# Kernel tuning notes

Hardware: AMD Instinct MI355X
Metric: run time of the kernel (lower is better)

The kernel has to match this reference:

```python
"""Two-layer interleaved hybrid backbone block for a diffusion / flow-matching generator over latent tokens.

Inputs:
  x      (BATCH, SEQ, D_MODEL)      noisy latent tokens (flattened grid, row = t // GRID_W, col = t % GRID_W)
  c      (BATCH, D_MODEL)           per-sample conditioning vector (timestep + pooled condition)
  ctx    (BATCH, CTX_LEN, D_MODEL)  context tokens (un-noised prefix of the same trunk)
  c_ctx  (D_MODEL,)                 learned constant modulation vector for context tokens
  plus all learned parameters (stacked per layer / per mixer type).
Output:
  (BATCH, SEQ, D_MODEL) latent stream after DEPTH layers.

Layer i uses token mixer (i mod 2): 0 = windowed GQA with per-head sink logit (banded 128-blocks),
1 = differential attention (swept over 128-query blocks). Every layer is followed by a squared-ReLU MLP.
Post-normalisation with DeepNorm: x <- LayerNorm(alpha * x + gate * sublayer(modulate(x))).
"""
import math
import jax, jax.numpy as jnp
from jax import lax

D_MODEL = 1024
BATCH = 16
SEQ = 2048
DEPTH = 2

GRID_W = 64
CTX_LEN = 256
N_MIXERS = 2
BLOCK = 128
WINDOW = 128
HEAD_DIM = 64
A_HEADS = D_MODEL // HEAD_DIM
A_KV_HEADS = max(1, A_HEADS // 8)
B_HEADS = D_MODEL // (2 * HEAD_DIM)
D_FF = 4 * D_MODEL
N_MOD = 6
ROPE_BASE = 10000.0
LN_EPS = 1e-5
SUBLN_EPS = 1e-5
NEG_INF = -1e30
DEEPNORM_ALPHA = (2 * DEPTH) ** 0.25
DEEPNORM_BETA = (8 * DEPTH) ** -0.25
N_A_LAYERS = (DEPTH + 1) // 2
N_B_LAYERS = DEPTH // 2


def layer_norm(x, g, b):
    x32 = x.astype(jnp.float32)
    mu = jnp.mean(x32, axis=-1, keepdims=True)
    var = jnp.mean(jnp.square(x32 - mu), axis=-1, keepdims=True)
    return ((x32 - mu) * lax.rsqrt(var + LN_EPS) * g + b).astype(x.dtype)


def axial_rope_tables(L):
    rows = L // GRID_W
    row = jnp.repeat(jnp.arange(rows, dtype=jnp.float32), GRID_W)
    col = jnp.tile(jnp.arange(GRID_W, dtype=jnp.float32), rows)
    n_freq = HEAD_DIM // 4
    inv = ROPE_BASE ** (-jnp.arange(n_freq, dtype=jnp.float32) / n_freq)
    ang = jnp.concatenate([row[:, None] * inv, col[:, None] * inv], axis=-1)
    return jnp.cos(ang), jnp.sin(ang)


def apply_rope(x, cos, sin):
    L = x.shape[1]
    shp = (1, L) + (1,) * (x.ndim - 3) + (HEAD_DIM // 2,)
    cs = cos.reshape(shp).astype(x.dtype)
    sn = sin.reshape(shp).astype(x.dtype)
    x1, x2 = jnp.split(x, 2, axis=-1)
    return jnp.concatenate([x1 * cs - x2 * sn, x1 * sn + x2 * cs], axis=-1)


def softmax_with_sink(s, sink):
    m = jnp.maximum(jnp.max(s, axis=-1, keepdims=True), sink)
    p = jnp.exp(s - m)
    return p / (jnp.sum(p, axis=-1, keepdims=True) + jnp.exp(sink - m))


def window_gqa(hx, hc, wq, wk, wv, wo, sink, cos, sin, need_ctx):
    B, L, _ = hx.shape
    C = hc.shape[1]
    G = A_HEADS // A_KV_HEADS
    nb = L // BLOCK
    scale = HEAD_DIM ** -0.5
    q = apply_rope((hx @ wq).reshape(B, L, A_KV_HEADS, G, HEAD_DIM), cos, sin)
    k = apply_rope((hx @ wk).reshape(B, L, A_KV_HEADS, HEAD_DIM), cos, sin)
    v = (hx @ wv).reshape(B, L, A_KV_HEADS, HEAD_DIM)
    kc = (hc @ wk).reshape(B, C, A_KV_HEADS, HEAD_DIM)
    vc = (hc @ wv).reshape(B, C, A_KV_HEADS, HEAD_DIM)
    sink_f = sink.astype(jnp.float32).reshape(A_KV_HEADS, G, 1, 1)
    pad = ((0, 0), (BLOCK, BLOCK), (0, 0), (0, 0))
    kp = jnp.pad(k, pad)
    vp = jnp.pad(v, pad)
    qb = jnp.moveaxis(q.reshape(B, nb, BLOCK, A_KV_HEADS, G, HEAD_DIM), 1, 0)
    qi = jnp.arange(BLOCK)[:, None]
    kj = jnp.arange(3 * BLOCK)[None, :]
    rel = qi + BLOCK - kj

    def block_fn(args):
        n, qblk = args
        kblk = lax.dynamic_slice_in_dim(kp, n * BLOCK, 3 * BLOCK, axis=1)
        vblk = lax.dynamic_slice_in_dim(vp, n * BLOCK, 3 * BLOCK, axis=1)
        kpos = n * BLOCK - BLOCK + kj
        valid = (jnp.abs(rel) <= WINDOW) & (kpos >= 0) & (kpos < L)
        s_lat = jnp.einsum('bqhgd,bkhd->bhgqk', qblk, kblk).astype(jnp.float32) * scale
        s_lat = jnp.where(valid, s_lat, NEG_INF)
        s_ctx = jnp.einsum('bqhgd,bchd->bhgqc', qblk, kc).astype(jnp.float32) * scale
        p = softmax_with_sink(jnp.concatenate([s_lat, s_ctx], axis=-1), sink_f).astype(v.dtype)
        o = jnp.einsum('bhgqk,bkhd->bqhgd', p[..., :3 * BLOCK], vblk)
        return o + jnp.einsum('bhgqc,bchd->bqhgd', p[..., 3 * BLOCK:], vc)

    ob = lax.map(block_fn, (jnp.arange(nb), qb))
    out_x = jnp.moveaxis(ob, 0, 1).reshape(B, L, A_HEADS * HEAD_DIM) @ wo
    out_c = None
    if need_ctx:
        qc = (hc @ wq).reshape(B, C, A_KV_HEADS, G, HEAD_DIM)
        s = jnp.einsum('bqhgd,bkhd->bhgqk', qc, kc).astype(jnp.float32) * scale
        p = softmax_with_sink(s, sink_f).astype(vc.dtype)
        out_c = jnp.einsum('bhgqk,bkhd->bqhgd', p, vc).reshape(B, C, A_HEADS * HEAD_DIM) @ wo
    return out_x, out_c


def diff_attention(hx, hc, wq, wk, wv, wo, lq1, lk1, lq2, lk2, subln_g, lam_init, cos, sin, need_ctx):
    B, L, _ = hx.shape
    C = hc.shape[1]
    H, d = B_HEADS, HEAD_DIM
    nb = L // BLOCK
    scale = d ** -0.5
    q = apply_rope((hx @ wq).reshape(B, L, H, 2, d), cos, sin)
    k = apply_rope((hx @ wk).reshape(B, L, H, 2, d), cos, sin)
    v = (hx @ wv).reshape(B, L, H, 2 * d)
    kc = (hc @ wk).reshape(B, C, H, 2, d)
    vc = (hc @ wv).reshape(B, C, H, 2 * d)
    lam = (jnp.exp(jnp.sum((lq1 * lk1).astype(jnp.float32)))
           - jnp.exp(jnp.sum((lq2 * lk2).astype(jnp.float32))) + lam_init)
    k_all = jnp.concatenate([k, kc], axis=1)
    v_all = jnp.concatenate([v, vc], axis=1)

    def diff_weights(qblk, keys):
        s = jnp.einsum('bqhtd,bkhtd->bhtqk', qblk, keys).astype(jnp.float32) * scale
        p = jax.nn.softmax(s, axis=-1)
        return p[:, :, 0] - lam * p[:, :, 1]

    def block_fn(qblk):
        a = diff_weights(qblk, k_all).astype(v.dtype)
        return jnp.einsum('bhqk,bkhe->bqhe', a, v_all)

    qb = jnp.moveaxis(q.reshape(B, nb, BLOCK, H, 2, d), 1, 0)
    ob = lax.map(block_fn, qb)
    ox = jnp.moveaxis(ob, 0, 1).reshape(B, L, H, 2 * d)

    def head_out(o):
        n = o.shape[1]
        o32 = o.astype(jnp.float32)
        o32 = o32 * lax.rsqrt(jnp.mean(jnp.square(o32), axis=-1, keepdims=True) + SUBLN_EPS)
        o32 = o32 * subln_g * (1.0 - lam_init)
        return o32.astype(o.dtype).reshape(B, n, H * 2 * d) @ wo

    out_x = head_out(ox)
    out_c = None
    if need_ctx:
        qc = (hc @ wq).reshape(B, C, H, 2, d)
        a = diff_weights(qc, kc).astype(vc.dtype)
        out_c = head_out(jnp.einsum('bhqk,bkhe->bqhe', a, vc))
    return out_x, out_c


def sqrelu_mlp(h, w1, w2):
    return jnp.square(jax.nn.relu(h @ w1)) @ w2


def setup_inputs(seed: int = 0) -> dict:
    key = jax.random.key(seed)
    ks = jax.random.split(key, 32)
    D = D_MODEL
    f32 = jnp.float32

    def nrm(k, shape, fan_in, gain=1.0):
        return jax.random.normal(k, shape, f32) * (gain * fan_in ** -0.5)

    def small(k, shape, s):
        return jax.random.normal(k, shape, f32) * s

    return {
        'x': jax.random.normal(ks[0], (BATCH, SEQ, D), f32),
        'c': jax.random.normal(ks[1], (BATCH, D), f32),
        'ctx': jax.random.normal(ks[2], (BATCH, CTX_LEN, D), f32),
        'c_ctx': jax.random.normal(ks[3], (D,), f32),
        'w_ada': nrm(ks[4], (DEPTH, D, N_MOD * D), D, 0.5),
        'b_ada': small(ks[5], (DEPTH, N_MOD * D), 0.02),
        'ln1_g': 1.0 + small(ks[6], (DEPTH, D), 0.05),
        'ln1_b': small(ks[7], (DEPTH, D), 0.02),
        'ln2_g': 1.0 + small(ks[8], (DEPTH, D), 0.05),
        'ln2_b': small(ks[9], (DEPTH, D), 0.02),
        'a_wq': nrm(ks[10], (N_A_LAYERS, D, A_HEADS * HEAD_DIM), D),
        'a_wk': nrm(ks[11], (N_A_LAYERS, D, A_KV_HEADS * HEAD_DIM), D),
        'a_wv': nrm(ks[12], (N_A_LAYERS, D, A_KV_HEADS * HEAD_DIM), D),
        'a_wo': nrm(ks[13], (N_A_LAYERS, A_HEADS * HEAD_DIM, D), A_HEADS * HEAD_DIM, DEEPNORM_BETA),
        'a_sink': small(ks[14], (N_A_LAYERS, A_HEADS), 1.0),
        'b_wq': nrm(ks[15], (N_B_LAYERS, D, B_HEADS * 2 * HEAD_DIM), D),
        'b_wk': nrm(ks[16], (N_B_LAYERS, D, B_HEADS * 2 * HEAD_DIM), D),
        'b_wv': nrm(ks[17], (N_B_LAYERS, D, B_HEADS * 2 * HEAD_DIM), D),
        'b_wo': nrm(ks[18], (N_B_LAYERS, B_HEADS * 2 * HEAD_DIM, D), B_HEADS * 2 * HEAD_DIM, DEEPNORM_BETA),
        'b_lq1': small(ks[19], (N_B_LAYERS, HEAD_DIM), 0.1),
        'b_lk1': small(ks[20], (N_B_LAYERS, HEAD_DIM), 0.1),
        'b_lq2': small(ks[21], (N_B_LAYERS, HEAD_DIM), 0.1),
        'b_lk2': small(ks[22], (N_B_LAYERS, HEAD_DIM), 0.1),
        'b_subln_g': 1.0 + small(ks[23], (N_B_LAYERS, 2 * HEAD_DIM), 0.05),
        'mlp_w1': nrm(ks[24], (DEPTH, D, D_FF), D),
        'mlp_w2': nrm(ks[25], (DEPTH, D_FF, D), D_FF, DEEPNORM_BETA),
    }


def reference(x, c, ctx, c_ctx, w_ada, b_ada, ln1_g, ln1_b, ln2_g, ln2_b,
              a_wq, a_wk, a_wv, a_wo, a_sink,
              b_wq, b_wk, b_wv, b_wo, b_lq1, b_lk1, b_lq2, b_lk2, b_subln_g,
              mlp_w1, mlp_w2):
    L = x.shape[1]
    cos, sin = axial_rope_tables(L)
    alpha = DEEPNORM_ALPHA
    for i in range(DEPTH):
        need_ctx = i < DEPTH - 1
        mod_x = jax.nn.silu(c) @ w_ada[i] + b_ada[i]
        mod_c = jax.nn.silu(c_ctx) @ w_ada[i] + b_ada[i]
        sh1, sc1, g1, sh2, sc2, g2 = jnp.split(mod_x[:, None, :], N_MOD, axis=-1)
        csh1, csc1, cg1, csh2, csc2, cg2 = jnp.split(mod_c, N_MOD, axis=-1)
        hx = x * (1.0 + sc1) + sh1
        hc = ctx * (1.0 + csc1) + csh1
        j = i // N_MIXERS
        if i % N_MIXERS == 0:
            ax, ac = window_gqa(hx, hc, a_wq[j], a_wk[j], a_wv[j], a_wo[j], a_sink[j], cos, sin, need_ctx)
        else:
            lam_init = 0.8 - 0.6 * math.exp(-0.3 * i)
            ax, ac = diff_attention(hx, hc, b_wq[j], b_wk[j], b_wv[j], b_wo[j],
                                    b_lq1[j], b_lk1[j], b_lq2[j], b_lk2[j], b_subln_g[j],
                                    lam_init, cos, sin, need_ctx)
        x = layer_norm(alpha * x + g1 * ax, ln1_g[i], ln1_b[i])
        fx = sqrelu_mlp(x * (1.0 + sc2) + sh2, mlp_w1[i], mlp_w2[i])
        x = layer_norm(alpha * x + g2 * fx, ln2_g[i], ln2_b[i])
        if need_ctx:
            ctx = layer_norm(alpha * ctx + cg1 * ac, ln1_g[i], ln1_b[i])
            fc = sqrelu_mlp(ctx * (1.0 + csc2) + csh2, mlp_w1[i], mlp_w2[i])
            ctx = layer_norm(alpha * ctx + cg2 * fc, ln2_g[i], ln2_b[i])
    return x
```

## Files before the change

### kernel.hip

```cpp
#include <hip/hip_runtime.h>
#include <hip/hip_cooperative_groups.h>
#include <cstdio>
#include <cstdint>
namespace cg = cooperative_groups;

constexpr int NB = 16, SEQ = 2048, CTXL = 256, DM = 1024, FF = 4096;
constexpr int ML = NB * SEQ, MC = NB * CTXL, MT = ML + MC;
constexpr int NMODC = 6 * DM;
constexpr float LOG2E = 1.4426950408889634f;
constexpr float DN_ALPHA = 1.4142135623730951f;
constexpr float LAM_INIT = 0.35550906759096926f;

namespace pg8 {
#define PG8_LAS __attribute__((address_space(3)))
typedef unsigned short bf16_t;
typedef short bf16x8 __attribute__((ext_vector_type(8)));
typedef float f32x4 __attribute__((ext_vector_type(4)));
typedef unsigned u32x4 __attribute__((ext_vector_type(4)));
constexpr int BM = 256, BK = 64, HALF = 128, HTB = HALF * BK * 2  , STAGE_BYTES = 8 * HTB, NXCD = 8, WGM = 8;

__host__ __device__ __forceinline__ int lds_byte(int r, int c) { const int st = (r >> 4) * 2 + (c >> 5), rr = r & 15, cc = c & 31, ob = rr * 64 + cc * 2; return st * 1024 + (ob ^ (((ob >> 9) & 1) << 5)); }
__host__ __device__ __forceinline__ void stage_rc(int b, int& R, int& C) { const int st = b / 1024, sb = b % 1024, swz = sb ^ (((sb >> 9) & 1) << 5); R = (st >> 1) * 16 + swz / 64; C = (st & 1) * 32 + (swz % 64) / 2; }
__host__ __device__ __forceinline__ int perm32(int rho) { const int n = rho >> 4, i = rho & 15; return 8 * (i >> 2) + 4 * n + (i & 3); }

struct Unit { int pm, pn; };
struct Gemm { const bf16_t* A; const bf16_t* Bt; int M, N, K; };

struct StaticOrder {
    int nM, nN, nwg, G, c;
    __host__ __device__ void init(int M, int N, int G_, int c_) { nM = M / BM; nN = N / BM; nwg = nM * nN; G = G_; c = c_; }
    __host__ __device__ bool next(int i, Unit& u) const {
        const long L = (long)i * G + c; if (L >= nwg) return false;
        int wgid = (int)L; { const int q = nwg / NXCD, r = nwg % NXCD, xcd = wgid % NXCD, off = wgid / NXCD; wgid = (xcd < r ? xcd * (q + 1) : r * (q + 1) + (xcd - r) * q) + off; }
        const int nig = WGM * nN, gid = wgid / nig, fm = gid * WGM, gsz = (nM - fm) < WGM ? (nM - fm) : WGM;
        u.pm = fm + ((wgid % nig) % gsz); u.pn = (wgid % nig) / gsz; return true;
    }
    __device__ __forceinline__ void a_ready(const Unit&) const {}
    __device__ __forceinline__ void done(const Unit&) const {}
};

__device__ __forceinline__ unsigned cvt_pk_bf16(float lo, float hi) { unsigned r; asm volatile("v_cvt_pk_bf16_f32 %0, %1, %2" : "=v"(r) : "v"(lo), "v"(hi)); return r; }
typedef float f32x2 __attribute__((ext_vector_type(2)));
typedef unsigned u32x2 __attribute__((ext_vector_type(2)));
struct EpiQKV {
    static constexpr bool PERM = true, AFTER_DRAIN = false;
    bf16_t *Q, *Kb, *Vb; int KW; float qscale;
    __device__ __forceinline__ void operator()(const f32x4 (&acc)[2][2][4][2], const Unit& u, int wr, int wc, int fr, int fq) const {
        const int row0 = u.pm * BM + wr * 64 + fr;
        const bool latent = (u.pm * BM) < ML;
        float invf[4];
#pragma unroll
        for (int e = 0; e < 4; ++e) invf[e] = __builtin_amdgcn_exp2f(-(float)(4 * fq + e) * (13.287712379549449f / 16.0f));
#pragma unroll
        for (int bj = 0; bj < 2; ++bj) {
            const int ctile = u.pn * BM + bj * HALF;
            bf16_t* dst; int ld, cbase; bool rope; float sc;
            if (ctile < DM) { dst = Q; ld = DM; cbase = ctile; rope = true; sc = qscale; }
            else if (ctile < DM + KW) { dst = Kb; ld = KW; cbase = ctile - DM; rope = true; sc = 1.f; }
            else { dst = Vb; ld = KW; cbase = ctile - DM - KW; rope = false; sc = 1.f; }
            rope = rope && latent;
            const int col0 = cbase + wc * 32 + 8 * fq;
#pragma unroll
            for (int ai = 0; ai < 2; ++ai)
#pragma unroll
                for (int m = 0; m < 4; ++m) {
                    const int row = row0 + ai * HALF + m * 16;
                    f32x4 v0 = acc[ai][bj][m][0], v1 = acc[ai][bj][m][1];
                    if (rope) {
                        const int t = row & (SEQ - 1);
                        const float pos = (float)((wc & 1) ? (t & 63) : (t >> 6));
                        f32x4 o0, o1;
#pragma unroll
                        for (int e = 0; e < 4; ++e) { const float ang = pos * invf[e]; const float cs = __cosf(ang), sn = __sinf(ang);
                            o0[e] = v0[e] * cs - v1[e] * sn; o1[e] = v0[e] * sn + v1[e] * cs; }
                        v0 = o0; v1 = o1;
                    }
                    v0 = v0 * sc; v1 = v1 * sc;
                    u32x4 w; w.x = cvt_pk_bf16(v0[0], v0[1]); w.y = cvt_pk_bf16(v0[2], v0[3]); w.z = cvt_pk_bf16(v1[0], v1[1]); w.w = cvt_pk_bf16(v1[2], v1[3]);
                    *(u32x4*)(dst + (size_t)row * ld + col0) = w;
                }
        }
    }
};
struct EpiRelu2 {
    static constexpr bool PERM = true, AFTER_DRAIN = false;
    bf16_t* O; int ldc;
    __device__ __forceinline__ void operator()(const f32x4 (&acc)[2][2][4][2], const Unit& u, int wr, int wc, int fr, int fq) const {
        const int row0 = u.pm * BM + wr * 64 + fr, col0 = u.pn * BM + wc * 32 + 8 * fq;
#pragma unroll
        for (int ai = 0; ai < 2; ++ai)
#pragma unroll
            for (int m = 0; m < 4; ++m) { bf16_t* rowp = O + (size_t)(row0 + ai * HALF + m * 16) * ldc + col0;
#pragma unroll
                for (int bj = 0; bj < 2; ++bj) { f32x4 v0 = acc[ai][bj][m][0], v1 = acc[ai][bj][m][1];
#pragma unroll
                    for (int e = 0; e < 4; ++e) { const float a = fmaxf(v0[e], 0.f), b = fmaxf(v1[e], 0.f); v0[e] = a * a; v1[e] = b * b; }
                    u32x4 w; w.x = cvt_pk_bf16(v0[0], v0[1]); w.y = cvt_pk_bf16(v0[2], v0[3]); w.z = cvt_pk_bf16(v1[0], v1[1]); w.w = cvt_pk_bf16(v1[2], v1[3]);
                    *(u32x4*)(rowp + bj * HALF) = w; } }
    }
};
struct EpiResid {
    static constexpr bool PERM = false, AFTER_DRAIN = false;
    const float *xl, *xc; float *yl, *yc; const float* gate;
    __device__ __forceinline__ void operator()(const f32x4 (&acc)[2][2][4][2], const Unit& u, int wr, int wc, int fr, int fq) const {
        const int prow = u.pm * BM;
        const bool latent = prow < ML;
        const float* xin = latent ? xl + (size_t)prow * DM : xc + (size_t)(prow - ML) * DM;
        float* yout = latent ? yl + (size_t)prow * DM : yc + (size_t)(prow - ML) * DM;
        const float* gp = gate + (size_t)(latent ? (prow >> 11) : 16) * NMODC;
        const int col0 = u.pn * BM + wc * 32 + 4 * fq;
        f32x4 gv[2][2];
#pragma unroll
        for (int bj = 0; bj < 2; ++bj)
#pragma unroll
            for (int n = 0; n < 2; ++n) gv[bj][n] = *(const f32x4*)(gp + col0 + bj * HALF + n * 16);
#pragma unroll
        for (int ai = 0; ai < 2; ++ai)
#pragma unroll
            for (int m = 0; m < 4; ++m) { const size_t off = (size_t)(wr * 64 + fr + ai * HALF + m * 16) * DM + col0;
#pragma unroll
                for (int bj = 0; bj < 2; ++bj)
#pragma unroll
                    for (int n = 0; n < 2; ++n) { const f32x4 xv = *(const f32x4*)(xin + off + bj * HALF + n * 16);
                        *(f32x4*)(yout + off + bj * HALF + n * 16) = xv * DN_ALPHA + gv[bj][n] * acc[ai][bj][m][n]; } }
    }
};


template <class Epi, class Sched, bool ALIGN_EPI = false, bool SP2 = false>
__device__ __forceinline__ void gemm_phase(PG8_LAS unsigned char* lds, const Gemm g, const Sched& S, const Epi& E) {
    int tid_ = threadIdx.x; asm volatile("" : "+v"(tid_));
    const int tid = tid_, wid = __builtin_amdgcn_readfirstlane(tid >> 6), lane = tid & 63, wr = wid >> 2, wc = wid & 3, fr = lane & 15, fq = lane >> 4;
    const int K = g.K, nt = K / BK;
    unsigned voffA[2], voffB[2];
#pragma unroll
    for (int i = 0; i < 2; ++i) { int R, C; stage_rc(tid * 16 + i * 8192, R, C); const int Rb = Epi::PERM ? ((R & ~31) + perm32(R & 31)) : R;
        voffA[i] = (unsigned)(R * K + C) * 2u; voffB[i] = (unsigned)(Rb * K + C) * 2u; }
    const size_t kstep = (size_t)(BK * 2);
    const size_t hstep = (size_t)HALF * K * 2;
    const size_t tstep = 2 * hstep;
    const unsigned ldsw = (unsigned)wid * 1024u;
    const int aoff = lds_byte(wr * 64 + fr, fq * 8), boff = lds_byte(wc * 32 + fr, fq * 8);
#define PG8_SA(b, h) (((b) * 2 + (h)) * HTB)
#define PG8_SB(b, h) ((4 + (b) * 2 + (h)) * HTB)
#define PG8_STAGE(bufoff, gbase, voff) do { _Pragma("unroll") for (int _i = 0; _i < 2; ++_i) \
        __builtin_amdgcn_global_load_lds((const unsigned*)((const char*)(gbase) + (voff)[_i]), (PG8_LAS unsigned*)(lds + (bufoff) + ldsw + _i * 8192), 16, 0, 0); } while (0)
#define PG8_LDA(dst, b, h) do { _Pragma("unroll") for (int m = 0; m < 4; ++m) _Pragma("unroll") for (int k = 0; k < 2; ++k) dst[m][k] = *(const PG8_LAS bf16x8*)(lds + PG8_SA(b, h) + aoff + m * 2048 + k * 1024); } while (0)
#define PG8_LDB(dst, b, h) do { _Pragma("unroll") for (int n = 0; n < 2; ++n) _Pragma("unroll") for (int k = 0; k < 2; ++k) dst[n][k] = *(const PG8_LAS bf16x8*)(lds + PG8_SB(b, h) + boff + n * 2048 + k * 1024); } while (0)
#define PG8_MMA(ai, bj, At, Bt) do { __builtin_amdgcn_s_setprio(1); _Pragma("unroll") for (int m = 0; m < 4; ++m) _Pragma("unroll") for (int n = 0; n < 2; ++n) _Pragma("unroll") for (int k = 0; k < 2; ++k) \
        acc[ai][bj][m][n] = __builtin_amdgcn_mfma_f32_16x16x32_bf16(Bt[n][k], At[m][k], acc[ai][bj][m][n], 0, 0, 0); __builtin_amdgcn_s_setprio(0); } while (0)
#define PG8_WAIT_V(n) asm volatile("s_waitcnt vmcnt(" #n ")" ::: "memory")
#define PG8_WAIT_L(n) asm volatile("s_waitcnt lgkmcnt(" #n ")" ::: "memory")
#define PG8_BAR __builtin_amdgcn_s_barrier()
#define PG8_SCHED __builtin_amdgcn_sched_barrier(0)
    Unit cur, nxt; int ui = 0;
    if (!S.next(0, cur)) return;
    f32x4 acc[2][2][4][2];
#pragma unroll
    for (int a = 0; a < 2; ++a)
#pragma unroll
        for (int b = 0; b < 2; ++b)
#pragma unroll
            for (int m = 0; m < 4; ++m)
#pragma unroll
                for (int n = 0; n < 2; ++n) acc[a][b][m][n] = (f32x4){0.f, 0.f, 0.f, 0.f};
    bf16x8 At[4][2], B0[2][2], B1[2][2];
    const char* cA = (const char*)g.A + (size_t)cur.pm * tstep; const char* cB = (const char*)g.Bt + (size_t)cur.pn * tstep;
    S.a_ready(cur);
    if constexpr (SP2) {
        PG8_STAGE(PG8_SB(0, 0), cB, voffB); PG8_STAGE(PG8_SB(0, 1), cB + hstep, voffB); PG8_STAGE(PG8_SA(0, 0), cA, voffA); PG8_STAGE(PG8_SA(0, 1), cA + hstep, voffA);
        if (wr == 1) PG8_BAR;
        PG8_WAIT_V(2); PG8_BAR;
        PG8_STAGE(PG8_SB(1, 0), cB + kstep, voffB); PG8_STAGE(PG8_SA(1, 0), cA + kstep, voffA); PG8_STAGE(PG8_SB(1, 1), cB + hstep + kstep, voffB);
        PG8_WAIT_V(6); PG8_BAR;
    } else {
        PG8_STAGE(PG8_SB(0, 0), cB, voffB); PG8_STAGE(PG8_SA(0, 0), cA, voffA); PG8_STAGE(PG8_SB(0, 1), cB + hstep, voffB); PG8_STAGE(PG8_SA(0, 1), cA + hstep, voffA);
        if (wr == 1) PG8_BAR;
        PG8_WAIT_V(4); PG8_BAR;
        PG8_STAGE(PG8_SB(1, 0), cB + kstep, voffB); PG8_STAGE(PG8_SA(1, 0), cA + kstep, voffA); PG8_STAGE(PG8_SB(1, 1), cB + hstep + kstep, voffB);
        PG8_WAIT_V(6); PG8_BAR;
    }
    for (;;) {
        const bool has_next = S.next(ui + 1, nxt);
        const char* nA = has_next ? (const char*)g.A + (size_t)nxt.pm * tstep : cA; const char* nB = has_next ? (const char*)g.Bt + (size_t)nxt.pn * tstep : cB;
        for (int t = 0; t < nt; t += 2) {
            const bool last = (t == nt - 2);
            const char* a1 = cA + (size_t)(t + 1) * kstep;
            const char* a2 = last ? nA : cA + (size_t)(t + 2) * kstep; const char* b2 = last ? nB : cB + (size_t)(t + 2) * kstep;
// ... 161 lines not shown
__device__ __forceinline__ float half_sum(float m) { auto rr = __builtin_amdgcn_permlane32_swap(__float_as_uint(m), __float_as_uint(m), false, false); return __uint_as_float(rr[0]) + __uint_as_float(rr[1]); }
__device__ __forceinline__ s16x4 vtr(LAS const unsigned char* p) { typedef short v4i16_t __attribute__((ext_vector_type(4))); return __builtin_bit_cast(s16x4, __builtin_amdgcn_ds_read_tr16_b64_v4i16((LAS v4i16_t*)p)); }

__device__ __forceinline__ void phase_mods(const Params& P, LAS unsigned char* lds) {
    int tid_ = threadIdx.x; asm volatile("" : "+v"(tid_));
    const int tid = tid_, lane = tid & 63, wave = __builtin_amdgcn_readfirstlane(tid >> 6);
    float* mod = (float*)(P.ws + WS_MOD);
    if (blockIdx.x == gridDim.x - 1 && tid == 0) {
        float s1 = 0.f, s2 = 0.f;
        for (int i = 0; i < 64; ++i) { s1 += P.in[19][i] * P.in[20][i]; s2 += P.in[21][i] * P.in[22][i]; }
        ((float*)(P.ws + WS_MISC))[0] = __expf(s1) - __expf(s2) + LAM_INIT;
    }
    if (blockIdx.x >= 192) return;
    LAS float* S = (LAS float*)lds;
    LAS float* red = (LAS float*)(lds + 17 * 1024 * 4);
    for (int i = tid; i < 17 * 1024; i += 512) { const int r = i >> 10, k = i & 1023; const float v = r < 16 ? P.in[1][r * 1024 + k] : P.in[3][k]; S[i] = v / (1.f + __expf(-v)); }
    __syncthreads();
    for (int u = blockIdx.x; u < 192; u += gridDim.x) {
        const int l = u / 96, g = u % 96, n = g * 64 + lane;
        const float* W = P.in[4] + (size_t)l * DM * NMODC + n;
        float acc[17];
#pragma unroll
        for (int r = 0; r < 17; ++r) acc[r] = 0.f;
        const int k0 = wave * 128;
#pragma unroll 2
        for (int k = k0; k < k0 + 128; k += 4) {
            const float w0 = W[(size_t)k * NMODC], w1 = W[(size_t)(k + 1) * NMODC], w2 = W[(size_t)(k + 2) * NMODC], w3 = W[(size_t)(k + 3) * NMODC];
#pragma unroll
            for (int r = 0; r < 17; ++r) { const f32x4 s = *(const LAS f32x4*)(S + r * 1024 + k); acc[r] += (w0 * s.x + w1 * s.y) + (w2 * s.z + w3 * s.w); }
        }
#pragma unroll
        for (int r = 0; r < 17; ++r) red[(wave * 17 + r) * 64 + lane] = acc[r];
        __syncthreads();
        for (int idx = tid; idx < 17 * 64; idx += 512) { const int r = idx >> 6, ln = idx & 63; float s = 0.f;
#pragma unroll
            for (int w = 0; w < 8; ++w) s += red[(w * 17 + r) * 64 + ln];
            const int nn = g * 64 + ln; mod[(size_t)(l * 17 + r) * NMODC + nn] = s + P.in[5][l * NMODC + nn]; }
        __syncthreads();
    }
}
__device__ __forceinline__ unsigned f2bf(float f) { unsigned u = __builtin_bit_cast(unsigned, f); return (u + 0x7fffu + ((u >> 16) & 1u)) >> 16; }
__device__ __forceinline__ unsigned pk2i(float lo, float hi) { return f2bf(lo) | (f2bf(hi) << 16); }
__device__ __forceinline__ void transpose_item(const float* W, int K, int N, bf16_t* WT, int row_off, bool perm, LAS float* scr, int item, int lane) {
    const int nblk = N / 32, kb = item / nblk, nb = item % nblk, k0 = 64 * kb, n0 = 32 * nb;
    int sp = n0 + (lane & 31);
    if (perm) { const int p = sp & 63; sp = (sp & ~63) + 16 * (p >> 5) + 4 * ((p >> 3) & 3) + (p & 3) + 32 * ((p >> 2) & 1); }
#pragma unroll 8
    for (int i = 0; i < 32; ++i) { const int kk = 2 * i + (lane >> 5); scr[kk * 33 + (lane & 31)] = W[(size_t)(k0 + kk) * N + sp]; }
    asm volatile("s_waitcnt lgkmcnt(0)" ::: "memory");
    const int c = lane & 7;
#pragma unroll
    for (int j = 0; j < 4; ++j) { const int n = (lane >> 3) + 8 * j; const LAS float* s = scr + (8 * c) * 33 + n;
        u32x4 o; o.x = pk2i(s[0 * 33], s[1 * 33]); o.y = pk2i(s[2 * 33], s[3 * 33]); o.z = pk2i(s[4 * 33], s[5 * 33]); o.w = pk2i(s[6 * 33], s[7 * 33]);
        *(u32x4*)(WT + (size_t)(row_off + n0 + n) * K + k0 + 8 * c) = o; }
    asm volatile("s_waitcnt lgkmcnt(0)" ::: "memory");
}
__device__ __forceinline__ void phase_weights(const Params& P, LAS unsigned char* lds) {
    int tid_ = threadIdx.x; asm volatile("" : "+v"(tid_));
    const int lane = tid_ & 63, wave = __builtin_amdgcn_readfirstlane(tid_ >> 6);
    LAS float* scr = (LAS float*)(lds + wave * 16384);
    const int gw = blockIdx.x * 8 + wave, NGW = gridDim.x * 8;
    unsigned char* ws = P.ws;
    constexpr int I_DD = 16 * 32, I_DK0 = 16 * 4, I_1 = 16 * 128, I_2 = 64 * 32;
    constexpr int NITEMS = (I_DD + 2 * I_DK0 + I_DD + I_1 + I_2) + (4 * I_DD + I_1 + I_2);
    for (int it = gw; it < NITEMS; it += NGW) {
        int r = it;
#define TR_ITEM(cnt, W, K, N, WT, roff, perm) if (r < (cnt)) { transpose_item((W), (K), (N), (bf16_t*)(ws + (WT)), (roff), (perm), scr, r, lane); continue; } r -= (cnt);
        TR_ITEM(I_DD,  P.in[10], DM, DM,  WS_WQKV0, 0, true)
        TR_ITEM(I_DK0, P.in[11], DM, 128, WS_WQKV0, DM, true)
        TR_ITEM(I_DK0, P.in[12], DM, 128, WS_WQKV0, DM + 128, false)
        TR_ITEM(I_DD,  P.in[13], DM, DM,  WS_WO0, 0, false)
        TR_ITEM(I_1,   P.in[24], DM, FF,  WS_W10, 0, false)
        TR_ITEM(I_2,   P.in[25], FF, DM,  WS_W20, 0, false)
        TR_ITEM(I_DD,  P.in[15], DM, DM,  WS_WQKV1, 0, true)
        TR_ITEM(I_DD,  P.in[16], DM, DM,  WS_WQKV1, DM, true)
        TR_ITEM(I_DD,  P.in[17], DM, DM,  WS_WQKV1, 2 * DM, false)
        TR_ITEM(I_DD,  P.in[18], DM, DM,  WS_WO1, 0, false)
        TR_ITEM(I_1,   P.in[24] + (size_t)DM * FF, DM, FF, WS_W11, 0, false)
        TR_ITEM(I_2,   P.in[25] + (size_t)FF * DM, FF, DM, WS_W21, 0, false)
#undef TR_ITEM
    }
}
template <bool DO_LN>
__device__ __forceinline__ void row_phase(int nrows, const float* srcL, const float* srcC, float* dstL, float* dstC, const float* lng, const float* lnb,
                                          const float* modl  , int sh_chunk, int sc_chunk, bf16_t* HB) {
    int tid_ = threadIdx.x; asm volatile("" : "+v"(tid_));
    const int lane = tid_ & 63, wave = __builtin_amdgcn_readfirstlane(tid_ >> 6);
    const int gw = blockIdx.x * 8 + wave, NGW = gridDim.x * 8;
    for (int row = gw; row < nrows; row += NGW) {
        const bool latent = row < ML;
        const size_t roff = latent ? (size_t)row * DM : (size_t)(row - ML) * DM;
        const f32x4* xr = (const f32x4*)((latent ? srcL : srcC) + roff) + lane;
        f32x4 v[4];
#pragma unroll
        for (int j = 0; j < 4; ++j) v[j] = xr[64 * j];
        if (DO_LN) {
            float s = 0.f;
#pragma unroll
            for (int j = 0; j < 4; ++j) s += (v[j].x + v[j].y) + (v[j].z + v[j].w);
            const float mean = wave_sum(s) * (1.f / DM); float s2 = 0.f;
#pragma unroll
            for (int j = 0; j < 4; ++j) { v[j] = v[j] - mean; s2 += (v[j].x * v[j].x + v[j].y * v[j].y) + (v[j].z * v[j].z + v[j].w * v[j].w); }
            const float rstd = 1.f / sqrtf(wave_sum(s2) * (1.f / DM) + 1e-5f);
            f32x4* yr = (f32x4*)((latent ? dstL : dstC) + roff) + lane;
#pragma unroll
            for (int j = 0; j < 4; ++j) { const f32x4 g = ((const f32x4*)lng)[lane + 64 * j], b = ((const f32x4*)lnb)[lane + 64 * j]; v[j] = v[j] * rstd * g + b; yr[64 * j] = v[j]; }
        }
        if (HB) {
            const float* mrow = modl + (size_t)(latent ? (row >> 11) : 16) * NMODC;
            u32x2* hr = (u32x2*)(HB + (size_t)row * DM) + lane;
#pragma unroll
            for (int j = 0; j < 4; ++j) { const f32x4 sh = ((const f32x4*)(mrow + sh_chunk * DM))[lane + 64 * j], sc = ((const f32x4*)(mrow + sc_chunk * DM))[lane + 64 * j];
                const f32x4 h = v[j] * (sc + 1.0f) + sh; u32x2 w; w.x = pk2(h.x, h.y); w.y = pk2(h.z, h.w); hr[64 * j] = w; }
        }
    }
}
#define MFMA32(a, b, c) __builtin_amdgcn_mfma_f32_32x32x16_bf16((a), (b), (c), 0, 0, 0)
__device__ __forceinline__ float max3f(float a, float b, float c) { float r; asm("v_max3_f32 %0, %1, %2, %3" : "=v"(r) : "v"(a), "v"(b), "v"(c)); return r; }
__device__ __forceinline__ float max2f(float a, float b) { float r; asm("v_max_f32_e32 %0, %1, %2" : "=v"(r) : "v"(a), "v"(b)); return r; }
__device__ __forceinline__ float half_max2(float m) { auto rr = __builtin_amdgcn_permlane32_swap(__float_as_uint(m), __float_as_uint(m), false, false); return max2f(__uint_as_float(rr[0]), __uint_as_float(rr[1])); }
template <int ND, bool NEXT>
__device__ __forceinline__ void softmax_tile(f32x16& p0, f32x16& p1, f32x16& n0, f32x16& n1, f32x16& negm, float& m, float& l, f32x16 (&o)[ND], bf16x8 (&pb)[2][2], bool first) {
    float a = max3f(p0[0], p0[1], p1[0]), b = max3f(p0[2], p0[3], p1[1]); a = max3f(a, p1[2], p1[3]);
#pragma unroll
    for (int i = 4; i < 16; i += 4) { a = max3f(a, p0[i], p0[i + 1]); b = max3f(b, p0[i + 2], p0[i + 3]); a = max3f(a, p1[i], p1[i + 1]); b = max3f(b, p1[i + 2], p1[i + 3]); }
    const float mx = half_max2(max2f(a, b));
    if (first || __builtin_amdgcn_ballot_w64(mx > 8.0f) != 0ull) {
        const float up = first ? mx : max2f(mx, 0.f);
        if (!first) { const float alpha = __builtin_amdgcn_exp2f(-up); l *= alpha;
#pragma unroll
            for (int d = 0; d < ND; ++d) o[d] = o[d] * alpha; }
        m += up;
        p0 = p0 - up; p1 = p1 - up; negm = negm - up;
        if (NEXT) { n0 = n0 - up; n1 = n1 - up; }
    }
    float rs = 0.f;
#pragma unroll
    for (int i = 0; i < 16; ++i) { p0[i] = __builtin_amdgcn_exp2f(p0[i]); p1[i] = __builtin_amdgcn_exp2f(p1[i]); rs += p0[i] + p1[i]; }
    l += rs;
#pragma unroll
    for (int s = 0; s < 2; ++s) {
        u32x4 w0, w1;
        w0.x = pk2(p0[8 * s + 0], p0[8 * s + 1]); w0.y = pk2(p0[8 * s + 2], p0[8 * s + 3]); w0.z = pk2(p0[8 * s + 4], p0[8 * s + 5]); w0.w = pk2(p0[8 * s + 6], p0[8 * s + 7]);
        w1.x = pk2(p1[8 * s + 0], p1[8 * s + 1]); w1.y = pk2(p1[8 * s + 2], p1[8 * s + 3]); w1.z = pk2(p1[8 * s + 4], p1[8 * s + 5]); w1.w = pk2(p1[8 * s + 6], p1[8 * s + 7]);
        pb[0][s] = __builtin_bit_cast(bf16x8, w0); pb[1][s] = __builtin_bit_cast(bf16x8, w1);
    }
}
#define SCHED_FENCE() __builtin_amdgcn_sched_barrier(0)
template <int ND, int VS>
__device__ __forceinline__ void pv_load(s16x4 (&v)[2][2], LAS const unsigned char* vb, int voff, int g) {
    const int ks = g / (ND / 2), dh = g % (ND / 2);
    LAS const unsigned char* a = vb + voff + ((ks >> 1) * 32 + (ks & 1) * 16) * VS + dh * 128;
#pragma unroll
    for (int j = 0; j < 2; ++j) { v[j][0] = vtr(a + j * 64); v[j][1] = vtr(a + 8 * VS + j * 64); }
}
template <int ND>
__device__ __forceinline__ void pv_mma(f32x16 (&o)[ND], const s16x4 (&v)[2][2], const bf16x8 (&pb)[2][2], int g) {
    const int ks = g / (ND / 2), dh = g % (ND / 2);
#pragma unroll
    for (int j = 0; j < 2; ++j) { const bf16x8 vf = {v[j][0][0], v[j][0][1], v[j][0][2], v[j][0][3], v[j][1][0], v[j][1][1], v[j][1][2], v[j][1][3]};
        o[2 * dh + j] = MFMA32(vf, pb[ks >> 1][ks & 1], o[2 * dh + j]); }
}
template <int ND, int VS>
__device__ __forceinline__ void pv_rest(f32x16 (&o)[ND], s16x4 (&vA)[2][2], const bf16x8 (&pb)[2][2], LAS const unsigned char* vb, int voff) {
    s16x4 vB[2][2];
#pragma unroll
    for (int g = 0; g < 2 * ND; g += 2) {
        pv_load<ND, VS>(vB, vb, voff, g + 1); SCHED_FENCE(); pv_mma<ND>(o, vA, pb, g); SCHED_FENCE();
        if (g + 2 < 2 * ND) { pv_load<ND, VS>(vA, vb, voff, g + 2); SCHED_FENCE(); }
        pv_mma<ND>(o, vB, pb, g + 1); SCHED_FENCE();
    }
}
// ... 101 lines not shown
#pragma unroll
            for (int d = 0; d < 4; ++d) o[d][i2] = 0.f; }
        u32x4 kreg[2], vreg[2];
#define TILE_ROW1(t) ((t) < 32 ? b * SEQ + (t) * 64 : ML + b * CTXL + ((t) - 32) * 64)
#define LOAD_TILE1(t) do { const size_t go = (size_t)(TILE_ROW1(t) + lkey) * DM + h * 128 + lch * 8; kreg[0] = *(const u32x4*)(Kg + go); vreg[0] = *(const u32x4*)(Vg + go); \
                           kreg[1] = *(const u32x4*)(Kg + go + 32 * DM); vreg[1] = *(const u32x4*)(Vg + go + 32 * DM); } while (0)
#define STORE_TILE1(st) do { *(LAS u32x4*)((st) + lkey * KS + lch * 16) = kreg[0]; *(LAS u32x4*)((st) + (lkey + 32) * KS + lch * 16) = kreg[1]; \
                             *(LAS u32x4*)((st) + 64 * KS + lkey * VS + lch * 16) = vreg[0]; *(LAS u32x4*)((st) + 64 * KS + (lkey + 32) * VS + lch * 16) = vreg[1]; } while (0)
#define QK_TILE1(st, a0, a1) do { _Pragma("unroll") for (int d0 = 0; d0 < 4; ++d0) { \
                const bf16x8 k0 = *(const LAS bf16x8*)((st) + r * KS + tmap * 128 + d0 * 32 + hi * 16), k1 = *(const LAS bf16x8*)((st) + (32 + r) * KS + tmap * 128 + d0 * 32 + hi * 16); \
                a0 = MFMA32(k0, qf[d0], d0 == 0 ? negm : a0); a1 = MFMA32(k1, qf[d0], d0 == 0 ? negm : a1); } } while (0)
        LOAD_TILE1(0); STORE_TILE1(lds); LOAD_TILE1(1); STORE_TILE1(lds + STAGE); __syncthreads();
        f32x16 pc0, pc1;
        QK_TILE1(lds, pc0, pc1);
        int oc = 0, on = STAGE, ow = 2 * STAGE;
        for (int t = 0; t < 36; ++t) {
            if (t + 2 < 36) LOAD_TILE1(t + 2);
            f32x16 pn0, pn1;
            QK_TILE1(lds + on, pn0, pn1);
            bf16x8 pb[2][2];
            softmax_tile<4, true>(pc0, pc1, pn0, pn1, negm, m, l, o, pb, t == 0);
            SCHED_FENCE();
            s16x4 vA[2][2];
            pv_load<4, VS>(vA, lds + oc + 64 * KS, voff, 0);
            pv_rest<4, VS>(o, vA, pb, lds + oc + 64 * KS, voff);
            if (t + 2 < 36) STORE_TILE1(lds + ow);
            __syncthreads();
            pc0 = pn0; pc1 = pn1;
            const int tmpo = oc; oc = on; on = ow; ow = tmpo;
        }
#undef QK_TILE1
#undef TILE_ROW1
#undef LOAD_TILE1
#undef STORE_TILE1
        const float inv = (tmap ? lam : 1.f) / half_sum(l);
        if (tmap == 1) {
#pragma unroll
            for (int d0 = 0; d0 < 4; ++d0)
#pragma unroll
                for (int i2 = 0; i2 < 16; ++i2) xch[(sq * 64 + d0 * 16 + i2) * 64 + lane] = o[d0][i2] * inv;
        }
        __syncthreads();
        if (tmap == 0) {
            float ss = 0.f;
#pragma unroll
            for (int d0 = 0; d0 < 4; ++d0)
#pragma unroll
                for (int i2 = 0; i2 < 16; ++i2) { const float v = o[d0][i2] * inv - xch[(sq * 64 + d0 * 16 + i2) * 64 + lane]; o[d0][i2] = v; ss += v * v; }
            ss = half_sum(ss);
            const float rs = (1.f - LAM_INIT) / sqrtf(ss * (1.f / 128.f) + 1e-5f);
            bf16_t* op = AO + (size_t)(qrow0 + r) * DM + h * 128 + 4 * hi;
#pragma unroll
            for (int d0 = 0; d0 < 4; ++d0)
#pragma unroll
                for (int tq = 0; tq < 4; ++tq) { const f32x4 g = *(const f32x4*)(subg + d0 * 32 + 8 * tq + 4 * hi);
                    u32x2 w; w.x = pk2(o[d0][4 * tq] * rs * g.x, o[d0][4 * tq + 1] * rs * g.y); w.y = pk2(o[d0][4 * tq + 2] * rs * g.z, o[d0][4 * tq + 3] * rs * g.w);
                    *(u32x2*)(op + d0 * 32 + 8 * tq) = w; }
        }
        __syncthreads();
    }
    __builtin_amdgcn_s_setprio(0);
}
__global__ void __launch_bounds__(512) fwd_megakernel(Params P) {
    extern __shared__ __attribute__((aligned(16))) unsigned char lds_raw[];
    LAS unsigned char* lds = (LAS unsigned char*)lds_raw;
    cg::grid_group grid = cg::this_grid();
    unsigned char* ws = P.ws;
    float* mod = (float*)(ws + WS_MOD);
    float* XC = (float*)(ws + WS_XC);
    bf16_t* HB = (bf16_t*)(ws + WS_HB);
    bf16_t* Qb = (bf16_t*)(ws + WS_Q); bf16_t* Kb = (bf16_t*)(ws + WS_K); bf16_t* Vb = (bf16_t*)(ws + WS_V); bf16_t* AO = (bf16_t*)(ws + WS_AO);
    bf16_t* HM = (bf16_t*)(ws + WS_HMID);
    const int G = gridDim.x, bid = blockIdx.x;

    unsigned* barw = (unsigned*)(ws + WS_BAR);
    if (bid == 0) for (int i = threadIdx.x; i < XCD_BAR_WORDS; i += 512) barw[i] = 0u;
    if (threadIdx.x < 2) ((LAS unsigned*)(lds + LDS_BARST))[threadIdx.x] = 0u;
    phase_mods(P, lds);
    __syncthreads();
    phase_weights(P, lds);
    grid.sync();
    (void)xcd_barrier_post(barw, (volatile LAS unsigned*)(lds + LDS_BARST));
#define GRID_SYNC() do { XcdBarrier bar_; bar_.bar = (unsigned*)(P.ws + WS_BAR); bar_.x = xb_xcc_id(); bar_.st = (volatile LAS unsigned*)(lds + LDS_BARST); xcd_barrier(bar_); } while (0)
    row_phase<false>(MT, P.in[0], P.in[2], nullptr, nullptr, nullptr, nullptr, mod, 0, 1, HB);
    GRID_SYNC();

    for (int layer = 0; layer < 2; ++layer) {
        const int Mrows = layer == 0 ? MT : ML;
        const float* modl = mod + (size_t)layer * 17 * NMODC;
        {
            const int KW = layer == 0 ? 128 : DM;
            pg8::Gemm g{HB, (const bf16_t*)(ws + (layer == 0 ? WS_WQKV0 : WS_WQKV1)), MT, DM + 2 * KW, DM};
            pg8::StaticOrder S; S.init(g.M, g.N, G, bid);
            pg8::EpiQKV E{Qb, Kb, Vb, KW, 0.125f * LOG2E};
            pg8::gemm_phase<pg8::EpiQKV, pg8::StaticOrder, true, true>(lds, g, S, E);
        }
        GRID_SYNC();
        if (layer == 0) attn_window_phase(P, lds); else attn_diff_phase(P, lds);
        GRID_SYNC();
        {
            pg8::Gemm g{AO, (const bf16_t*)(ws + (layer == 0 ? WS_WO0 : WS_WO1)), Mrows, DM, DM};
            pg8::StaticOrder S; S.init(g.M, g.N, G, bid);
            pg8::EpiResid E{layer == 0 ? P.in[0] : P.out, layer == 0 ? P.in[2] : XC, P.out, XC, modl + 2 * DM};
            pg8::gemm_phase<pg8::EpiResid, pg8::StaticOrder, true, true>(lds, g, S, E);
        }
        GRID_SYNC();
        row_phase<true>(Mrows, P.out, XC, P.out, XC, P.in[6] + layer * DM, P.in[7] + layer * DM, modl, 3, 4, HB);
        GRID_SYNC();
        {
            pg8::Gemm g{HB, (const bf16_t*)(ws + (layer == 0 ? WS_W10 : WS_W11)), Mrows, FF, DM};
            pg8::StaticOrder S; S.init(g.M, g.N, G, bid);
            pg8::EpiRelu2 E{HM, FF};
            pg8::gemm_phase<pg8::EpiRelu2, pg8::StaticOrder, true, true>(lds, g, S, E);
        }
        GRID_SYNC();
        {
            pg8::Gemm g{HM, (const bf16_t*)(ws + (layer == 0 ? WS_W20 : WS_W21)), Mrows, DM, FF};
            pg8::StaticOrder S; S.init(g.M, g.N, G, bid);
            pg8::EpiResid E{P.out, XC, P.out, XC, modl + 5 * DM};
            pg8::gemm_phase<pg8::EpiResid, pg8::StaticOrder, true, true>(lds, g, S, E);
        }
        GRID_SYNC();
        row_phase<true>(Mrows, P.out, XC, P.out, XC, P.in[8] + layer * DM, P.in[9] + layer * DM, modl + 17 * NMODC, 0, 1, layer == 0 ? HB : nullptr);
        if (layer == 0) GRID_SYNC();
    }
}

extern "C" void kernel_launch(void* const* d_in, const int* in_sizes, int n_in, void* d_out, int out_size, void* d_ws, size_t ws_size, hipStream_t stream) {
    static int grid_blocks = 0;
    if (grid_blocks == 0) {
        if (n_in != 26 || out_size != ML * DM || ws_size < WS_END) { fprintf(stderr, "kernel_launch: unexpected shapes (n_in %d out %d ws %zu)\n", n_in, out_size, ws_size); grid_blocks = -1; return; }
        int dev = 0, cus = 0, per_cu = 0;
        hipGetDevice(&dev);
        hipDeviceGetAttribute(&cus, hipDeviceAttributeMultiprocessorCount, dev);
        hipFuncSetAttribute((const void*)fwd_megakernel, hipFuncAttributeMaxDynamicSharedMemorySize, LDS_BYTES);
        hipOccupancyMaxActiveBlocksPerMultiprocessor(&per_cu, (const void*)fwd_megakernel, 512, LDS_BYTES);
        if (per_cu < 1) { fprintf(stderr, "kernel_launch: occupancy query reports %d blocks per CU\n", per_cu); per_cu = 1; }
        grid_blocks = cus * per_cu;
        (void)hipGetLastError();
    }
    if (grid_blocks < 0) return;
    Params p{};
    for (int i = 0; i < 26; ++i) p.in[i] = (const float*)d_in[i];
    p.out = (float*)d_out; p.ws = (unsigned char*)d_ws;
    void* args[] = {&p};
    hipError_t e = hipLaunchCooperativeKernel((const void*)fwd_megakernel, dim3(grid_blocks), dim3(512), args, LDS_BYTES, stream);
    if (e != hipSuccess) fprintf(stderr, "cooperative launch failed: %s (grid %d)\n", hipGetErrorString(e), grid_blocks);
}
```

Baseline: 2.886 ms.

## Overlap context-row FF2 GEMM with latent-row LayerNorm on split block groups

The layer-0 second MLP GEMM is split into latent rows and context rows. The context-row GEMM runs on the first 64 blocks while the other blocks apply the final LayerNorm to latent rows at the same time. A separate phase then normalises the context rows. This aims to hide the row-phase latency behind GEMM work, at the cost of an extra grid barrier and a less balanced GEMM on a subset of blocks.

```diff
diff --git a/kernel.hip b/kernel.hip
--- a/kernel.hip
+++ b/kernel.hip
@@ -102,8 +102,9 @@
 struct EpiResid {
     static constexpr bool PERM = false, AFTER_DRAIN = false;
     const float *xl, *xc; float *yl, *yc; const float* gate;
+    int row_base;
     __device__ __forceinline__ void operator()(const f32x4 (&acc)[2][2][4][2], const Unit& u, int wr, int wc, int fr, int fq) const {
-        const int prow = u.pm * BM;
+        const int prow = u.pm * BM + row_base;
         const bool latent = prow < ML;
         const float* xin = latent ? xl + (size_t)prow * DM : xc + (size_t)(prow - ML) * DM;
         float* yout = latent ? yl + (size_t)prow * DM : yc + (size_t)(prow - ML) * DM;
@@ -431,12 +432,13 @@
     }
 }
 template <bool DO_LN>
-__device__ __forceinline__ void row_phase(int nrows, const float* srcL, const float* srcC, float* dstL, float* dstC, const float* lng, const float* lnb,
+__device__ __forceinline__ void row_phase(int row_lo, int nrows, int blk_lo, int nblk, const float* srcL, const float* srcC, float* dstL, float* dstC, const float* lng, const float* lnb,
                                           const float* modl  , int sh_chunk, int sc_chunk, bf16_t* HB) {
     int tid_ = threadIdx.x; asm volatile("" : "+v"(tid_));
     const int lane = tid_ & 63, wave = __builtin_amdgcn_readfirstlane(tid_ >> 6);
-    const int gw = blockIdx.x * 8 + wave, NGW = gridDim.x * 8;
-    for (int row = gw; row < nrows; row += NGW) {
+    const int gw = ((int)blockIdx.x - blk_lo) * 8 + wave, NGW = nblk * 8;
+    if (gw < 0 || gw >= NGW) return;
+    for (int row = row_lo + gw; row < nrows; row += NGW) {
         const bool latent = row < ML;
         const size_t roff = latent ? (size_t)row * DM : (size_t)(row - ML) * DM;
         const f32x4* xr = (const f32x4*)((latent ? srcL : srcC) + roff) + lane;
@@ -704,7 +706,7 @@
     grid.sync();
     (void)xcd_barrier_post(barw, (volatile LAS unsigned*)(lds + LDS_BARST));
 #define GRID_SYNC() do { XcdBarrier bar_; bar_.bar = (unsigned*)(P.ws + WS_BAR); bar_.x = xb_xcc_id(); bar_.st = (volatile LAS unsigned*)(lds + LDS_BARST); xcd_barrier(bar_); } while (0)
-    row_phase<false>(MT, P.in[0], P.in[2], nullptr, nullptr, nullptr, nullptr, mod, 0, 1, HB);
+    row_phase<false>(0, MT, 0, G, P.in[0], P.in[2], nullptr, nullptr, nullptr, nullptr, mod, 0, 1, HB);
     GRID_SYNC();
 
     for (int layer = 0; layer < 2; ++layer) {
@@ -723,11 +725,11 @@
         {
             pg8::Gemm g{AO, (const bf16_t*)(ws + (layer == 0 ? WS_WO0 : WS_WO1)), Mrows, DM, DM};
             pg8::StaticOrder S; S.init(g.M, g.N, G, bid);
-            pg8::EpiResid E{layer == 0 ? P.in[0] : P.out, layer == 0 ? P.in[2] : XC, P.out, XC, modl + 2 * DM};
+            pg8::EpiResid E{layer == 0 ? P.in[0] : P.out, layer == 0 ? P.in[2] : XC, P.out, XC, modl + 2 * DM, 0};
             pg8::gemm_phase<pg8::EpiResid, pg8::StaticOrder, true, true>(lds, g, S, E);
         }
         GRID_SYNC();
-        row_phase<true>(Mrows, P.out, XC, P.out, XC, P.in[6] + layer * DM, P.in[7] + layer * DM, modl, 3, 4, HB);
+        row_phase<true>(0, Mrows, 0, G, P.out, XC, P.out, XC, P.in[6] + layer * DM, P.in[7] + layer * DM, modl, 3, 4, HB);
         GRID_SYNC();
         {
             pg8::Gemm g{HB, (const bf16_t*)(ws + (layer == 0 ? WS_W10 : WS_W11)), Mrows, FF, DM};
@@ -737,13 +739,27 @@
         }
         GRID_SYNC();
         {
-            pg8::Gemm g{HM, (const bf16_t*)(ws + (layer == 0 ? WS_W20 : WS_W21)), Mrows, DM, FF};
+            pg8::Gemm g{HM, (const bf16_t*)(ws + (layer == 0 ? WS_W20 : WS_W21)), ML, DM, FF};
             pg8::StaticOrder S; S.init(g.M, g.N, G, bid);
-            pg8::EpiResid E{P.out, XC, P.out, XC, modl + 5 * DM};
+            pg8::EpiResid E{P.out, XC, P.out, XC, modl + 5 * DM, 0};
             pg8::gemm_phase<pg8::EpiResid, pg8::StaticOrder, true, true>(lds, g, S, E);
         }
         GRID_SYNC();
-        row_phase<true>(Mrows, P.out, XC, P.out, XC, P.in[8] + layer * DM, P.in[9] + layer * DM, modl + 17 * NMODC, 0, 1, layer == 0 ? HB : nullptr);
+        const int NCG = (layer == 0 && G >= 128) ? 64 : 0;
+        if (layer == 0) {
+            if (bid < NCG || NCG == 0) {
+                pg8::Gemm g{HM + (size_t)ML * FF, (const bf16_t*)(ws + WS_W20), MC, DM, FF};
+                pg8::StaticOrder S; S.init(g.M, g.N, NCG ? NCG : G, bid);
+                pg8::EpiResid E{P.out, XC, P.out, XC, modl + 5 * DM, ML};
+                pg8::gemm_phase<pg8::EpiResid, pg8::StaticOrder, true, true>(lds, g, S, E);
+            }
+            if (NCG == 0) GRID_SYNC();
+        }
+        row_phase<true>(0, ML, NCG, G - NCG, P.out, XC, P.out, XC, P.in[8] + layer * DM, P.in[9] + layer * DM, modl + 17 * NMODC, 0, 1, layer == 0 ? HB : nullptr);
+        if (layer == 0) {
+            GRID_SYNC();
+            row_phase<true>(ML, MT, 0, G, P.out, XC, P.out, XC, P.in[8] + layer * DM, P.in[9] + layer * DM, modl + 17 * NMODC, 0, 1, HB);
+        }
         if (layer == 0) GRID_SYNC();
     }
 }
```

After: 2.825 ms. 1.02x faster.
